# Kernel optimization log

Hardware: AMD Instinct MI355X
Metric: run time of the kernel (lower is better)

The kernel has to match this reference:

```python
"""Hybrid interleaved decoder trunk: 4 residual layers alternating two causal token mixers.

Layer i uses mixer (i mod 2): even layers use gated linear attention (GLA, chunked form,
low-rank data-dependent per-channel decay); odd layers use MoBA block-sparse softmax attention
(blocks of 256 keys, per-query top-3 fully-past blocks by q . mean(k) plus its own causal block,
QK-RMSNorm and full-head-dim rotary). Every mixer is followed by a dense squared-ReLU MLP.
Every sub-layer is pre-RMSNorm'd and adaLN-modulated (shift, scale, gate) from a per-sequence
conditioning vector c.

Inputs:  x (BATCH, SEQ, D_MODEL) f32, c (BATCH, D_MODEL) f32, positions (BATCH, SEQ) int32,
         plus per-layer parameters.
Output:  (BATCH, SEQ, D_MODEL)
"""
import jax, jax.numpy as jnp
from jax import lax
import numpy as np

D_MODEL = 1024
BATCH = 1
SEQ = 16384
DEPTH = 4

N_MIXERS = 2
EPS = 1e-6
GLA_HEADS = 4
GLA_DK = D_MODEL // 2 // GLA_HEADS
GLA_DV = D_MODEL // GLA_HEADS
GLA_GATE_RANK = 16
GLA_GATE_NORM = 16.0
GLA_CHUNK = 64
GLA_IN = 2 * GLA_HEADS * GLA_DK + 2 * GLA_HEADS * GLA_DV + GLA_GATE_RANK
MOBA_HEADS = 8
MOBA_HD = D_MODEL // MOBA_HEADS
MOBA_BLOCK = 256
MOBA_TOPK = 3
MOBA_QCHUNK = 64
MOBA_IN = 3 * MOBA_HEADS * MOBA_HD
ROPE_THETA = 10000.0
D_FF = 4 * D_MODEL
N_GLA_LAYERS = (DEPTH + 1) // 2
N_MOBA_LAYERS = DEPTH // 2


def rms_norm(t, g):
    tf = t.astype(jnp.float32)
    y = tf * lax.rsqrt(jnp.mean(tf * tf, axis=-1, keepdims=True) + EPS)
    return (y * g.astype(jnp.float32)).astype(t.dtype)


def rope(t, positions):
    half = t.shape[-1] // 2
    inv_freq = ROPE_THETA ** (-jnp.arange(half, dtype=jnp.float32) / half)
    ang = positions.astype(jnp.float32)[..., None] * inv_freq
    cos = jnp.cos(ang)[:, :, None, :]
    sin = jnp.sin(ang)[:, :, None, :]
    t1, t2 = t[..., :half], t[..., half:]
    return jnp.concatenate([t1 * cos - t2 * sin, t2 * cos + t1 * sin], axis=-1)


def gla_mixer(h, w_in, w_gate_up, b_gate, onorm_g, w_out):
    """Chunked gated linear attention: S_t = diag(a_t) S_{t-1} + k_t v_t^T, o_t = q_t S_t."""
    B, S, _ = h.shape
    H, DK, DV, L = GLA_HEADS, GLA_DK, GLA_DV, GLA_CHUNK
    NC = S // L
    f32 = jnp.float32
    splits = np.cumsum([H * DK, H * DK, H * DV, H * DV]).tolist()
    q, k, v, r, glr = jnp.split(h @ w_in, splits, axis=-1)
    g = jax.nn.log_sigmoid((glr @ w_gate_up + b_gate).astype(f32)) / GLA_GATE_NORM
    q = q.astype(f32).reshape(B, NC, L, H, DK) * (DK ** -0.5)
    k = k.astype(f32).reshape(B, NC, L, H, DK)
    v = v.astype(f32).reshape(B, NC, L, H, DV)
    G = jnp.cumsum(g.reshape(B, NC, L, H, DK), axis=2)
    G_last = G[:, :, -1]
    q_dec = q * jnp.exp(G)
    k_inv = k * jnp.exp(-G)
    causal = jnp.tril(jnp.ones((L, L), dtype=bool))
    A = jnp.where(causal, jnp.einsum('bnihd,bnjhd->bnhij', q_dec, k_inv), 0.0)
    o_intra = jnp.einsum('bnhij,bnjhv->bnihv', A, v)
    k_tail = k * jnp.exp(G_last[:, :, None] - G)
    U = jnp.einsum('bnjhd,bnjhv->bnhdv', k_tail, v)
    decay = jnp.exp(G_last)

    def step(state, inp):
        a, u = inp
        return a[..., None] * state + u, state

    _, states = lax.scan(step, jnp.zeros((B, H, DK, DV), f32),
                         (jnp.moveaxis(decay, 1, 0), jnp.moveaxis(U, 1, 0)))
    states = jnp.moveaxis(states, 0, 1)
    o_inter = jnp.einsum('bnihd,bnhdv->bnihv', q_dec, states)
    o = (o_intra + o_inter).reshape(B, S, H, DV)
    o = rms_norm(o, onorm_g).reshape(B, S, H * DV) * jax.nn.silu(r.astype(f32))
    return o.astype(h.dtype) @ w_out


def moba_mixer(h, positions, w_in, q_norm_g, k_norm_g, w_out):
    """MoBA: each query attends to its own block (causal) plus top-k fully-past blocks."""
    B, S, _ = h.shape
    H, HD, BS, C = MOBA_HEADS, MOBA_HD, MOBA_BLOCK, MOBA_QCHUNK
    f32 = jnp.float32
    q, k, v = jnp.split(h @ w_in, 3, axis=-1)
    q = rope(rms_norm(q.reshape(B, S, H, HD).astype(f32), q_norm_g), positions)
    k = rope(rms_norm(k.reshape(B, S, H, HD).astype(f32), k_norm_g), positions)
    v = v.reshape(B, S, H, HD).astype(f32)
    NB = -(-S // BS)
    Sp = NB * BS
    pad = ((0, 0), (0, Sp - S), (0, 0), (0, 0))
    q, k, v = jnp.pad(q, pad), jnp.pad(k, pad), jnp.pad(v, pad)
    k_blocks = k.reshape(B, NB, BS, H, HD).transpose(0, 3, 1, 2, 4)
    v_blocks = v.reshape(B, NB, BS, H, HD).transpose(0, 3, 1, 2, 4)
    k_mean = jnp.mean(k_blocks, axis=3)
    gate = jnp.einsum('bshd,bhnd->bshn', q, k_mean)
    own_blk = jnp.arange(Sp) // BS
    past = jnp.arange(NB)[None, :] < own_blk[:, None]
    gate = jnp.where(past[None, :, None, :], gate, -jnp.inf)
    topk = min(MOBA_TOPK, NB)
    _, sel = lax.top_k(gate, topk)
    valid = sel < own_blk[None, :, None, None]

    NQ = Sp // C

    def chunkify(t):
        return jnp.moveaxis(t.reshape(B, NQ, C, *t.shape[2:]), 1, 0)

    scale = HD ** -0.5
    b_idx = jnp.arange(B)[:, None, None, None]
    h_idx = jnp.arange(H)[None, None, :, None]
    q_off = jnp.arange(C)
    k_off = jnp.arange(BS)

    def attend(args):
        ci, qc, sc, vc = args
        s0 = ci * C
        start = (s0 // BS) * BS
        k_own = lax.dynamic_slice_in_dim(k, start, BS, axis=1)
        v_own = lax.dynamic_slice_in_dim(v, start, BS, axis=1)
        kg = k_blocks[b_idx, h_idx, sc]
        vg = v_blocks[b_idx, h_idx, sc]
        s_sel = jnp.einsum('bchd,bchjkd->bchjk', qc, kg) * scale
        s_sel = jnp.where(vc[..., None], s_sel, -jnp.inf).reshape(B, C, H, topk * BS)
        s_own = jnp.einsum('bchd,bkhd->bchk', qc, k_own) * scale
        causal = (start + k_off)[None, :] <= (s0 + q_off)[:, None]
        s_own = jnp.where(causal[None, :, None, :], s_own, -jnp.inf)
        p = jax.nn.softmax(jnp.concatenate([s_sel, s_own], axis=-1), axis=-1)
        p_sel = p[..., :topk * BS].reshape(B, C, H, topk, BS)
        p_own = p[..., topk * BS:]
        return (jnp.einsum('bchjk,bchjkd->bchd', p_sel, vg)
                + jnp.einsum('bchk,bkhd->bchd', p_own, v_own))

    out = lax.map(attend, (jnp.arange(NQ), chunkify(q), chunkify(sel), chunkify(valid)))
    out = jnp.moveaxis(out, 0, 1).reshape(B, Sp, H * HD)[:, :S]
    return out.astype(h.dtype) @ w_out


def sq_relu_mlp(h, w1, w2):
    return jnp.square(jax.nn.relu(h @ w1)) @ w2


def setup_inputs(seed: int = 0) -> dict:
    key = jax.random.key(seed)
    ks = jax.random.split(key, 20)
    D = D_MODEL
    nrm = lambda k, shape, fan_in: jax.random.normal(k, shape, jnp.float32) * (fan_in ** -0.5)
    x = jax.random.normal(ks[0], (BATCH, SEQ, D), jnp.float32)
    c = jax.random.normal(ks[1], (BATCH, D), jnp.float32)
    positions = jnp.broadcast_to(jnp.arange(SEQ, dtype=jnp.int32), (BATCH, SEQ))
    return {
        "x": x,
        "c": c,
        "positions": positions,
        "ada_w": nrm(ks[2], (DEPTH, D, 6 * D), D),
        "ada_b": 0.01 * jax.random.normal(ks[3], (DEPTH, 6 * D), jnp.float32),
        "norm_mix_g": 1.0 + 0.05 * jax.random.normal(ks[4], (DEPTH, D), jnp.float32),
        "norm_mlp_g": 1.0 + 0.05 * jax.random.normal(ks[5], (DEPTH, D), jnp.float32),
        "gla_w_in": nrm(ks[6], (N_GLA_LAYERS, D, GLA_IN), D),
        "gla_w_gate_up": nrm(ks[7], (N_GLA_LAYERS, GLA_GATE_RANK, GLA_HEADS * GLA_DK), GLA_GATE_RANK),
        "gla_b_gate": 0.01 * jax.random.normal(ks[8], (N_GLA_LAYERS, GLA_HEADS * GLA_DK), jnp.float32),
        "gla_onorm_g": 1.0 + 0.05 * jax.random.normal(ks[9], (N_GLA_LAYERS, GLA_DV), jnp.float32),
        "gla_w_out": nrm(ks[10], (N_GLA_LAYERS, GLA_HEADS * GLA_DV, D), GLA_HEADS * GLA_DV),
        "moba_w_in": nrm(ks[11], (N_MOBA_LAYERS, D, MOBA_IN), D),
        "moba_q_norm_g": 1.0 + 0.05 * jax.random.normal(ks[12], (N_MOBA_LAYERS, MOBA_HD), jnp.float32),
        "moba_k_norm_g": 1.0 + 0.05 * jax.random.normal(ks[13], (N_MOBA_LAYERS, MOBA_HD), jnp.float32),
        "moba_w_out": nrm(ks[14], (N_MOBA_LAYERS, MOBA_HEADS * MOBA_HD, D), MOBA_HEADS * MOBA_HD),
        "mlp_w1": nrm(ks[15], (DEPTH, D, D_FF), D),
        "mlp_w2": nrm(ks[16], (DEPTH, D_FF, D), D_FF),
    }


def reference(x, c, positions, ada_w, ada_b, norm_mix_g, norm_mlp_g,
              gla_w_in, gla_w_gate_up, gla_b_gate, gla_onorm_g, gla_w_out,
              moba_w_in, moba_q_norm_g, moba_k_norm_g, moba_w_out,
              mlp_w1, mlp_w2):
    c_act = jax.nn.silu(c)
    for i in range(DEPTH):
        mod = (c_act @ ada_w[i] + ada_b[i])[:, None, :]
        sh1, sc1, g1, sh2, sc2, g2 = jnp.split(mod, 6, axis=-1)
        h = rms_norm(x, norm_mix_g[i]) * (1 + sc1) + sh1
        j = i // N_MIXERS
        if i % N_MIXERS == 0:
            y = gla_mixer(h, gla_w_in[j], gla_w_gate_up[j], gla_b_gate[j],
                          gla_onorm_g[j], gla_w_out[j])
        else:
            y = moba_mixer(h, positions, moba_w_in[j], moba_q_norm_g[j],
                           moba_k_norm_g[j], moba_w_out[j])
        x = x + g1 * y
        h = rms_norm(x, norm_mlp_g[i]) * (1 + sc2) + sh2
        x = x + g2 * sq_relu_mlp(h, mlp_w1[i], mlp_w2[i])
    return x
```

## Files before the change

kernel.hip:

```cpp
#include <hip/hip_runtime.h>
#include <hip/hip_cooperative_groups.h>
#include <cstdio>
#include <cstdint>
#include <cmath>
namespace cg = cooperative_groups;
constexpr int D = 1024, S = 16384, DEPTH = 4, DFF = 4096;
constexpr int GLA_IN = 3088, MB_IN = 3072;
constexpr float EPS = 1e-6f;
#ifndef PROBE
#define PROBE 0
#endif
#ifndef TCAT
#define TCAT 0
#endif
#ifndef TBLK
#define TBLK 0
#endif
#define LAS __attribute__((address_space(3)))
#define GAS __attribute__((address_space(1)))
typedef unsigned short bf16_t;
typedef short bf16x8 __attribute__((ext_vector_type(8)));
typedef short s16x4 __attribute__((ext_vector_type(4)));
typedef float f32x4 __attribute__((ext_vector_type(4)));
typedef float f32x16 __attribute__((ext_vector_type(16)));
// ... 820 lines not shown
    for (int e = 0; e < 8; ++e) { g1[e] = g[8 * j + e] * gsc; g2[e] = g[64 + 8 * j + e] * gsc; a1[e] = 0.f; a2[e] = 0.f; }
#pragma unroll 2
    for (int it = 0; it < 8; ++it) {
        const int t = pm * 256 + (it * 8 + F.wave) * 4 + ts;
        bf16_t* p = QKV + (size_t)t * 3072 + which * 1024 + (h0 + hs) * 128 + 8 * j;
        const u32x4 ra = *(const u32x4*)p, rb = *(const u32x4*)(p + 64);
        const f32x4 c0 = *(const f32x4*)(COS + (size_t)t * 64 + 8 * j), c1 = *(const f32x4*)(COS + (size_t)t * 64 + 8 * j + 4);
        const f32x4 s0 = *(const f32x4*)(SIN + (size_t)t * 64 + 8 * j), s1 = *(const f32x4*)(SIN + (size_t)t * 64 + 8 * j + 4);
        float x1[8] = {bflo(ra.x), bfhi(ra.x), bflo(ra.y), bfhi(ra.y), bflo(ra.z), bfhi(ra.z), bflo(ra.w), bfhi(ra.w)};
        float x2[8] = {bflo(rb.x), bfhi(rb.x), bflo(rb.y), bfhi(rb.y), bflo(rb.z), bfhi(rb.z), bflo(rb.w), bfhi(rb.w)};
        const float cs[8] = {c0.x, c0.y, c0.z, c0.w, c1.x, c1.y, c1.z, c1.w};
        const float sn[8] = {s0.x, s0.y, s0.z, s0.w, s1.x, s1.y, s1.z, s1.w};
        float ss = 0.f;
#pragma unroll
        for (int e = 0; e < 8; ++e) ss += x1[e] * x1[e] + x2[e] * x2[e];
        ss += __shfl_xor(ss, 1); ss += __shfl_xor(ss, 2); ss += __shfl_xor(ss, 4);
        const float r = 1.0f / sqrtf(ss * (1.f / 128.f) + EPS);
        float o1[8], o2[8];
#pragma unroll
        for (int e = 0; e < 8; ++e) { const float y1 = x1[e] * r * g1[e], y2 = x2[e] * r * g2[e]; o1[e] = y1 * cs[e] - y2 * sn[e]; o2[e] = y2 * cs[e] + y1 * sn[e]; a1[e] += o1[e]; a2[e] += o2[e]; }
        u32x4 wa, wb;
        wa.x = cvtpk(o1[0], o1[1]); wa.y = cvtpk(o1[2], o1[3]); wa.z = cvtpk(o1[4], o1[5]); wa.w = cvtpk(o1[6], o1[7]);
        wb.x = cvtpk(o2[0], o2[1]); wb.y = cvtpk(o2[2], o2[3]); wb.z = cvtpk(o2[4], o2[5]); wb.w = cvtpk(o2[6], o2[7]);
        *(u32x4*)p = wa; *(u32x4*)(p + 64) = wb;
    }
    if (which) {
#pragma unroll
        for (int e = 0; e < 8; ++e) { a1[e] += __shfl_xor(a1[e], 16); a1[e] += __shfl_xor(a1[e], 32); a2[e] += __shfl_xor(a2[e], 16); a2[e] += __shfl_xor(a2[e], 32); }
        LAS float* red = (LAS float*)lds;
        if (ts == 0) {
#pragma unroll
            for (int e = 0; e < 8; ++e) { red[(F.wave * 2 + hs) * 128 + 8 * j + e] = a1[e]; red[(F.wave * 2 + hs) * 128 + 64 + 8 * j + e] = a2[e]; } }
        __syncthreads();
        if (F.tid < 256) { const int hh = F.tid >> 7, d = F.tid & 127; float s = 0.f;
#pragma unroll
            for (int w = 0; w < 8; ++w) s += red[(w * 2 + hh) * 128 + d];
            KMEAN[((size_t)(h0 + hh) * 64 + pm) * 128 + d] = s * (1.f / 256.f); }
        __syncthreads();
    }
}
__device__ __forceinline__ void moba_m1_tail(const Frame& F0, int G, int c, bf16_t* __restrict__ QKV, const float* __restrict__ COS, const float* __restrict__ SIN,
                                             const float* __restrict__ qg, const float* __restrict__ kg, float* __restrict__ KMEAN) {
    const Frame F = opaque(F0);
    pg8::StaticOrder So; So.init(S, 3072, G, c);
#pragma unroll 1
    for (int i = 0; i < 3; ++i) {
        pg8::Unit u; if (!So.next(i, u)) break;
        if (u.pn < 8) moba_m1_tile(F, u.pm, u.pn, QKV, COS, SIN, qg, kg, KMEAN);
    }
}
#define MB_INS(v, i) do { const float v_ = (v); const int i_ = (i); \
    const bool b0_ = v_ > v0 || (v_ == v0 && i_ < i0), b1_ = v_ > v1 || (v_ == v1 && i_ < i1), b2_ = v_ > v2 || (v_ == v2 && i_ < i2); \
    if (b0_) { v2 = v1; i2 = i1; v1 = v0; i1 = i0; v0 = v_; i0 = i_; } else if (b1_) { v2 = v1; i2 = i1; v1 = v_; i1 = i_; } else if (b2_) { v2 = v_; i2 = i_; } } while (0)
__device__ __forceinline__ void moba_m2(const Frame& F0, const bf16_t* __restrict__ QKV, const float* __restrict__ KMEAN, unsigned* __restrict__ gcnt, int* __restrict__ LIST) {
    const Frame F = opaque(F0);
    LAS unsigned char* lds = F.lds;
    LAS int* cntl = (LAS int*)lds;
    LAS float* kml = (LAS float*)(lds + 1024);
    const int h2 = F.lane >> 5, l31 = F.lane & 31, w = F.wave;
    for (int u = F.vcu; u < 512; u += F.G) {
        const int b = u >> 3, h = u & 7;
        if (b == 0) continue;
        if (F.tid < 64) cntl[F.tid] = 0;
#pragma unroll
        for (int k = 0; k < 4; ++k) { const int idx = F.tid + 512 * k, nr = idx >> 5, c4 = (idx & 31) * 4;
            if (nr < b) { const f32x4 v = *(const f32x4*)(KMEAN + ((size_t)h * 64 + nr) * 128 + c4); *(LAS f32x4*)(kml + nr * 132 + c4) = v; } }
        __syncthreads();
        const int t = b * 256 + 32 * w + l31;
        bf16x8 qf[8];
#pragma unroll
        for (int s = 0; s < 8; ++s) qf[s] = *(const bf16x8*)(QKV + (size_t)t * 3072 + h * 128 + 16 * s + 8 * h2);
        float v0 = -INFINITY, v1 = -INFINITY, v2 = -INFINITY; int i0 = 64, i1 = 64, i2 = 64;
#pragma unroll
        for (int nb = 0; nb < 2; ++nb) {
            if (nb == 1 && b <= 32) continue;
            f32x16 acc;
#pragma unroll
            for (int r = 0; r < 16; ++r) acc[r] = 0.f;
            const LAS float* kmp = kml + (32 * nb + l31) * 132 + 8 * h2;
#pragma unroll
            for (int s = 0; s < 8; ++s) {
                const f32x4 ka = *(const LAS f32x4*)(kmp + 16 * s), kb = *(const LAS f32x4*)(kmp + 16 * s + 4);
                u32x4 hi; hi.x = cvtpk(ka.x, ka.y); hi.y = cvtpk(ka.z, ka.w); hi.z = cvtpk(kb.x, kb.y); hi.w = cvtpk(kb.z, kb.w);
                u32x4 lo; lo.x = cvtpk(ka.x - bflo(hi.x), ka.y - bfhi(hi.x)); lo.y = cvtpk(ka.z - bflo(hi.y), ka.w - bfhi(hi.y));
                lo.z = cvtpk(kb.x - bflo(hi.z), kb.y - bfhi(hi.z)); lo.w = cvtpk(kb.z - bflo(hi.w), kb.w - bfhi(hi.w));
                acc = MFMA32(__builtin_bit_cast(bf16x8, hi), qf[s], acc);
                acc = MFMA32(__builtin_bit_cast(bf16x8, lo), qf[s], acc);
            }
#pragma unroll
            for (int r = 0; r < 16; ++r) { const int n = 32 * nb + crow(r, h2); const float gv = (n < b) ? acc[r] : -INFINITY; MB_INS(gv, n); }
        }
        { const float p0 = __shfl_xor(v0, 32), p1 = __shfl_xor(v1, 32), p2 = __shfl_xor(v2, 32); const int q0 = __shfl_xor(i0, 32), q1 = __shfl_xor(i1, 32), q2 = __shfl_xor(i2, 32);
          MB_INS(p0, q0); MB_INS(p1, q1); MB_INS(p2, q2); }
        int pos0 = 0, pos1 = 0, pos2 = 0;
        const bool e0 = (h2 == 0) && (v0 > -INFINITY), e1 = (h2 == 0) && (v1 > -INFINITY), e2 = (h2 == 0) && (v2 > -INFINITY);
        if (e0) pos0 = __hip_atomic_fetch_add(cntl + i0, 1, __ATOMIC_RELAXED, __HIP_MEMORY_SCOPE_WORKGROUP);
        if (e1) pos1 = __hip_atomic_fetch_add(cntl + i1, 1, __ATOMIC_RELAXED, __HIP_MEMORY_SCOPE_WORKGROUP);
        if (e2) pos2 = __hip_atomic_fetch_add(cntl + i2, 1, __ATOMIC_RELAXED, __HIP_MEMORY_SCOPE_WORKGROUP);
        __syncthreads();
        if (F.tid < 64) { const int c = cntl[F.tid]; int base = 0; if (c > 0) base = (int)__hip_atomic_fetch_add(gcnt + h * 64 + F.tid, (unsigned)c, __ATOMIC_RELAXED, __HIP_MEMORY_SCOPE_AGENT); cntl[64 + F.tid] = base; }
        __syncthreads();
        int* lst = LIST + (size_t)h * MB_LIST_H;
        if (e0) lst[mb_list_off(i0) + cntl[64 + i0] + pos0] = (t << 2) | 0;
        if (e1) lst[mb_list_off(i1) + cntl[64 + i1] + pos1] = (t << 2) | 1;
        if (e2) lst[mb_list_off(i2) + cntl[64 + i2] + pos2] = (t << 2) | 2;
        __syncthreads();
    }
}
constexpr int MB_HALF = 128 * 256;
__device__ __forceinline__ unsigned off_x(unsigned row, unsigned ch) { return 256u * row + 16u * (ch ^ (((row & 3) << 2) | ((row >> 2) & 3))); }
__device__ __forceinline__ void mb_decode(int v, const LAS int* pre, const unsigned* __restrict__ gcnt, int& h, int& n, int& count, int& lbase, bool& own) {
    if (v < 512) { n = v >> 3; h = v & 7; count = 256; lbase = 0; own = true; return; }
    const int x = v - 512; int lo_ = 0, hi_ = 511;
    while (lo_ < hi_) { const int mid = (lo_ + hi_) >> 1; if (pre[mid] > x) hi_ = mid; else lo_ = mid + 1; }
    const int hn = lo_; h = hn >> 6; n = hn & 63;
    const int tile = x - (hn ? pre[hn - 1] : 0);
    count = (int)gcnt[hn] - tile * 256; if (count > 256) count = 256;
    lbase = h * MB_LIST_H + mb_list_off(n) + tile * 256; own = false;
}
#define MB_STAGE(hh_, nn_, hf_, buf_) do { _Pragma("unroll") for (int k_ = 0; k_ < 4; ++k_) { const int pc_ = w * 4 + k_;               \
        const int r_ = 4 * pc_ + (F.lane >> 4); const int ch_ = (F.lane & 15) ^ (((r_ & 3) << 2) | ((r_ >> 2) & 3)); \
        const bf16_t* src_ = QKV + (size_t)((nn_) * 256 + (hf_) * 128 + r_) * 3072 + 1024 + (hh_) * 128 + 8 * ch_; \
        __builtin_amdgcn_global_load_lds((const unsigned*)src_, (LAS unsigned*)(lds + (buf_) * 2 * MB_HALF + pc_ * 1024), 16, 0, 0); \
        __builtin_amdgcn_global_load_lds((const unsigned*)(src_ + 1024), (LAS unsigned*)(lds + (buf_) * 2 * MB_HALF + MB_HALF + pc_ * 1024), 16, 0, 0); } } while (0)
#define MB_VMWAIT() asm volatile("s_waitcnt vmcnt(0)" ::: "memory")
#define MB_ENT(entv_, own_, nn_, cnt_, lb_) do { const int qi_ = 32 * w + l31; \
        if (own_) entv_ = (((nn_) * 256 + qi_) << 2) | 3; else entv_ = (qi_ < (cnt_)) ? LIST[(lb_) + qi_] : -1; } while (0)
#define MB_GATHER(entv_, qv_, nn_, hh_) do { \
        const int tq_ = (entv_ >= 0) ? (entv_ >> 2) : ((nn_) * 256); \
        _Pragma("unroll") for (int s_ = 0; s_ < 8; ++s_) qv_[s_] = *(const bf16x8*)(QKV + (size_t)tq_ * 3072 + (hh_) * 128 + 16 * s_ + 8 * h2); } while (0)
#define MB_COMPUTE(buf_, hf_, nkt_, own_) do { \
        const LAS unsigned char* kb_ = lds + (buf_) * 2 * MB_HALF + 256 * l31; \
        const LAS unsigned char* vb_ = lds + (buf_) * 2 * MB_HALF + MB_HALF + 256 * (4 * h2 + vq) + 8 * (vp & 1); \
        _Pragma("unroll 1") for (int kt_ = 0; kt_ < (nkt_); ++kt_) { \
            bf16x8 ka_[4]; \
            _Pragma("unroll") for (int s_ = 0; s_ < 4; ++s_) ka_[s_] = *(const LAS bf16x8*)(kb_ + kt_ * (32 * 256) + 16 * ((2 * s_ + h2) ^ fK)); \
            f32x16 acc_; _Pragma("unroll") for (int r_ = 0; r_ < 16; ++r_) acc_[r_] = 0.f; \
            _Pragma("unroll") for (int s_ = 0; s_ < 4; ++s_) acc_ = MFMA32(ka_[s_], qf[s_], acc_); \
            _Pragma("unroll") for (int s_ = 0; s_ < 4; ++s_) ka_[s_] = *(const LAS bf16x8*)(kb_ + kt_ * (32 * 256) + 16 * ((2 * (s_ + 4) + h2) ^ fK)); \
            _Pragma("unroll") for (int s_ = 0; s_ < 4; ++s_) acc_ = MFMA32(ka_[s_], qf[s_ + 4], acc_); \
            s16x4 vl0_[4], vh0_[4]; \
            _Pragma("unroll") for (int db_ = 0; db_ < 4; ++db_) { const LAS unsigned char* vp_ = vb_ + (kt_ * 32) * 256 + 64 * (db_ ^ vq); \
                vl0_[db_] = vtr(vp_ + 16 * (vj ^ h2)); vh0_[db_] = vtr(vp_ + 8 * 256 + 16 * (vj ^ (2 + h2))); } \
            float pr_[16]; \
            _Pragma("unroll") for (int r_ = 0; r_ < 16; ++r_) { float p_ = __builtin_amdgcn_exp2f(acc_[r_]); if ((own_) && (128 * (hf_) + 32 * kt_ + crow(r_, h2) > 32 * w + l31)) p_ = 0.f; pr_[r_] = p_; lsum += p_; } \
            { u32x4 pk_; pk_.x = cvtpk(pr_[0], pr_[1]); pk_.y = cvtpk(pr_[2], pr_[3]); pk_.z = cvtpk(pr_[4], pr_[5]); pk_.w = cvtpk(pr_[6], pr_[7]); \
              const bf16x8 pb_ = __builtin_bit_cast(bf16x8, pk_); \
              _Pragma("unroll") for (int db_ = 0; db_ < 4; ++db_) O[db_] = MFMA32(__builtin_shufflevector(vl0_[db_], vh0_[db_], 0, 1, 2, 3, 4, 5, 6, 7), pb_, O[db_]); } \
            _Pragma("unroll") for (int db_ = 0; db_ < 4; ++db_) { const LAS unsigned char* vp_ = vb_ + (kt_ * 32 + 16) * 256 + 64 * (db_ ^ vq); \
                vl0_[db_] = vtr(vp_ + 16 * (vj ^ h2)); vh0_[db_] = vtr(vp_ + 8 * 256 + 16 * (vj ^ (2 + h2))); } \
            { u32x4 pk_; pk_.x = cvtpk(pr_[8], pr_[9]); pk_.y = cvtpk(pr_[10], pr_[11]); pk_.z = cvtpk(pr_[12], pr_[13]); pk_.w = cvtpk(pr_[14], pr_[15]); \
              const bf16x8 pb_ = __builtin_bit_cast(bf16x8, pk_); \
              _Pragma("unroll") for (int db_ = 0; db_ < 4; ++db_) O[db_] = MFMA32(__builtin_shufflevector(vl0_[db_], vh0_[db_], 0, 1, 2, 3, 4, 5, 6, 7), pb_, O[db_]); } } } while (0)
__device__ __forceinline__ void moba_m3(const Frame& F0, const bf16_t* __restrict__ QKV, const unsigned* __restrict__ gcnt, const int* __restrict__ LIST,
                                        bf16_t* __restrict__ OPART01, bf16_t* __restrict__ OPART2, bf16_t* __restrict__ MIX, float* __restrict__ LPART) {
    const Frame F = opaque(F0);
    LAS unsigned char* lds = F.lds;
    LAS int* pre = (LAS int*)(lds + MB_PRE);
    const int h2 = F.lane >> 5, l31 = F.lane & 31, w = F.wave;
    const int fK = ((l31 & 3) << 2) | ((l31 >> 2) & 3);
    const int vq = (F.lane & 15) >> 2, vp = F.lane & 3, vj = 2 * ((F.lane >> 4) & 1) + (vp >> 1);
    { int v = ((int)gcnt[F.tid] + 255) >> 8; pre[F.tid] = v; __syncthreads();
#pragma unroll 1
      for (int o = 1; o < 512; o <<= 1) { const int add = (F.tid >= o) ? pre[F.tid - o] : 0; __syncthreads(); pre[F.tid] += add; __syncthreads(); } }
    const int total = 512 + pre[511];
    const int n_units = (total - F.vcu + F.G - 1) / F.G;
    if (n_units == 0) return;
#define MB_UNIT_V(it_) (F.vcu + (it_) * F.G)
    int h, n, count, lbase; bool own;
    mb_decode(MB_UNIT_V(0), pre, gcnt, h, n, count, lbase, own);
    int ent; bf16x8 qf[8];
    MB_ENT(ent, own, n, count, lbase);
    MB_GATHER(ent, qf, n, h);
    MB_STAGE(h, n, 0, 0);
    MB_VMWAIT();
    __syncthreads();
#pragma unroll 1
    for (int it = 0; it < n_units; ++it) {
        f32x16 O[4];
#pragma unroll
        for (int db = 0; db < 4; ++db)
#pragma unroll
            for (int r = 0; r < 16; ++r) O[db][r] = 0.f;
        float lsum = 0.f;
        MB_STAGE(h, n, 1, 1);
        { const int nkt = own ? ((w + 1 < 4) ? (w + 1) : 4) : 4; MB_COMPUTE(0, 0, nkt, own); }
        const bool more = (it + 1 < n_units);
        int h_n = h, n_n = n, count_n = count, lbase_n = lbase; bool own_n = own;
        int ent_n = -1;
        if (more) { mb_decode(MB_UNIT_V(it + 1), pre, gcnt, h_n, n_n, count_n, lbase_n, own_n); MB_ENT(ent_n, own_n, n_n, count_n, lbase_n); }
        MB_VMWAIT();
        __syncthreads();
        if (more) MB_STAGE(h_n, n_n, 0, 0);
        { const int nkt = own ? ((w >= 4) ? (w - 3) : 0) : 4; MB_COMPUTE(1, 1, nkt, own); }
        const int ent_c = ent, h_c = h;
        if (more) MB_GATHER(ent_n, qf, n_n, h_n);
        lsum += __shfl_xor(lsum, 32);
        if (ent_c >= 0 && h2 == 0) LPART[((size_t)(ent_c & 3) * S + (ent_c >> 2)) * 8 + h_c] = lsum;
        __syncthreads();
        {
            LAS unsigned char* ost = lds + MB_OST + w * MB_OSTW;
#pragma unroll
            for (int db = 0; db < 4; ++db)
#pragma unroll
                for (int g = 0; g < 4; ++g) { u32x2 o; o.x = cvtpk(O[db][4 * g + 0], O[db][4 * g + 1]); o.y = cvtpk(O[db][4 * g + 2], O[db][4 * g + 3]);
                    *(LAS u32x2*)(ost + l31 * 264 + 2 * (32 * db + 8 * g + 4 * h2)) = o; }
            asm volatile("s_waitcnt lgkmcnt(0)" ::: "memory");
#pragma unroll
            for (int i = 0; i < 8; ++i) {
                const int row = 4 * i + (F.lane >> 4), ch = F.lane & 15;
                const int er = __shfl(ent_c, row);
                const u32x4 v = *(const LAS u32x4*)(ost + row * 264 + 16 * ch);
                if (er >= 0) { const int sl = er & 3, tq = er >> 2;
                    bf16_t* dst = ((sl == 3) ? (MIX + (size_t)tq * D) : (sl == 2) ? (OPART2 + (size_t)tq * D) : (OPART01 + ((size_t)sl * S + tq) * D)) + h_c * 128 + 8 * ch;
                    *(u32x4*)dst = v; }
            }
        }
        if (more) { h = h_n; n = n_n; count = count_n; lbase = lbase_n; own = own_n; ent = ent_n; }
        MB_VMWAIT();
        __syncthreads();
    }
#undef MB_UNIT_V
}
__device__ __forceinline__ void moba_m4(const Frame& F0, const bf16_t* __restrict__ OPART01, const bf16_t* __restrict__ OPART2, const float* __restrict__ LPART, bf16_t* __restrict__ MIX) {
    const Frame F = opaque(F0);
    for (int it = F.vcu * NTHR + F.tid; it < S * 128; it += F.G * NTHR) {
        const int t = it >> 7, c8 = it & 127, h = c8 >> 4;
        const int nsel = (t >> 8) < 3 ? (t >> 8) : 3;
        const u32x4 m = *(const u32x4*)(MIX + (size_t)t * D + c8 * 8);
        float o[8] = {bflo(m.x), bfhi(m.x), bflo(m.y), bfhi(m.y), bflo(m.z), bfhi(m.z), bflo(m.w), bfhi(m.w)};
        float l = LPART[((size_t)3 * S + t) * 8 + h];
#pragma unroll
        for (int sl = 0; sl < 3; ++sl) {
            if (sl < nsel) {
                const u32x4 p = *(const u32x4*)(((sl == 2) ? (OPART2 + (size_t)t * D) : (OPART01 + ((size_t)sl * S + t) * D)) + c8 * 8);
                o[0] += bflo(p.x); o[1] += bfhi(p.x); o[2] += bflo(p.y); o[3] += bfhi(p.y); o[4] += bflo(p.z); o[5] += bfhi(p.z); o[6] += bflo(p.w); o[7] += bfhi(p.w);
                l += LPART[((size_t)sl * S + t) * 8 + h];
            }
        }
        const float inv = 1.f / l;
        u32x4 r; r.x = cvtpk(o[0] * inv, o[1] * inv); r.y = cvtpk(o[2] * inv, o[3] * inv); r.z = cvtpk(o[4] * inv, o[5] * inv); r.w = cvtpk(o[6] * inv, o[7] * inv);
        *(u32x4*)(MIX + (size_t)t * D + c8 * 8) = r;
    }
}
__device__ __forceinline__ float wave_max(float v) {
#pragma unroll
    for (int o = 1; o < 64; o <<= 1) v = fmaxf(v, __shfl_xor(v, o));
    return v;
}
__device__ __forceinline__ float logsigmoid_f(float x) { return fminf(x, 0.f) - log1pf(expf(-fabsf(x))); }
__global__ void nk_gla_gate(const float* __restrict__ glr, const float* __restrict__ wup, const float* __restrict__ bg, float* __restrict__ g) {
    const size_t idx = (size_t)blockIdx.x * blockDim.x + threadIdx.x;
    const int t = (int)(idx >> 9), j = (int)(idx & 511);
    float acc = bg[j];
#pragma unroll
    for (int r = 0; r < 16; ++r) acc += glr[(size_t)t * 16 + r] * wup[r * 512 + j];
    g[idx] = logsigmoid_f(acc) * (1.f / 16.f);
}
__global__ __launch_bounds__(256) void nk_gla_recur(const bf16_t* __restrict__ qkv, const float* __restrict__ g, float* __restrict__ o) {
    __shared__ float sq[16][128], sk[16][128], sa[16][128];
    const int h = blockIdx.x, tid = threadIdx.x;
    float St[128];
#pragma unroll
    for (int d = 0; d < 128; ++d) St[d] = 0.f;
    const float qs = 0.08838834764831845f;
    for (int t0 = 0; t0 < S; t0 += 16) {
        float vv[16];
#pragma unroll
        for (int tt = 0; tt < 16; ++tt) vv[tt] = bf2f(qkv[(size_t)(t0 + tt) * 3072 + 1024 + h * 256 + tid]);
#pragma unroll
        for (int i = 0; i < 8; ++i) {
            const int e = tid + i * 256, tok = e >> 7, d = e & 127;
            const bf16_t* row = qkv + (size_t)(t0 + tok) * 3072;
            sq[tok][d] = bf2f(row[h * 128 + d]) * qs;
            sk[tok][d] = bf2f(row[512 + h * 128 + d]);
            sa[tok][d] = expf(g[(size_t)(t0 + tok) * 512 + h * 128 + d]);
        }
        __syncthreads();
#pragma unroll 1
        for (int tt = 0; tt < 16; ++tt) {
            const float v = vv[0];
#pragma unroll
            for (int i = 0; i < 15; ++i) vv[i] = vv[i + 1];
            float acc = 0.f;
#pragma unroll
            for (int d = 0; d < 128; ++d) { St[d] = sa[tt][d] * St[d] + sk[tt][d] * v; acc += sq[tt][d] * St[d]; }
            o[(size_t)(t0 + tt) * D + h * 256 + tid] = acc;
        }
        __syncthreads();
    }
}
__global__ __launch_bounds__(256) void nk_gla_post(const float* __restrict__ o, const bf16_t* __restrict__ qkv, const float* __restrict__ og, bf16_t* __restrict__ mix) {
    const int w = blockIdx.x * 4 + (threadIdx.x >> 6), lane = threadIdx.x & 63;
    const int t = w >> 2, h = w & 3;
    f32x4 v = *(const f32x4*)(o + (size_t)t * D + h * 256 + lane * 4);
    const float ss = wave_sum(v.x * v.x + v.y * v.y + v.z * v.z + v.w * v.w);
    const float r = 1.0f / sqrtf(ss * (1.f / 256.f) + EPS);
    const f32x4 gg = *(const f32x4*)(og + lane * 4);
    const bf16_t* rp = qkv + (size_t)t * 3072 + 2048 + h * 256 + lane * 4;
    bf16_t* mp = mix + (size_t)t * D + h * 256 + lane * 4;
#pragma unroll
    for (int e = 0; e < 4; ++e) { const float rr = bf2f(rp[e]); const float y = v[e] * r * gg[e] * (rr / (1.f + expf(-rr))); mp[e] = (bf16_t)(cvtpk(y, 0.f) & 0xffffu); }
}
__global__ __launch_bounds__(256) void nk_moba_qk(bf16_t* __restrict__ qkv, const int* __restrict__ pos, const float* __restrict__ qg, const float* __restrict__ kg) {
    const int w = blockIdx.x * 4 + (threadIdx.x >> 6), lane = threadIdx.x & 63;
    const int t = w >> 4, which = (w >> 3) & 1, h = w & 7;
    bf16_t* p = qkv + (size_t)t * 3072 + which * 1024 + h * 128;
    const float* g = which ? kg : qg;
    float t1 = bf2f(p[lane]), t2 = bf2f(p[lane + 64]);
    const float ss = wave_sum(t1 * t1 + t2 * t2);
    const float r = 1.0f / sqrtf(ss * (1.f / 128.f) + EPS);
    t1 = t1 * r * g[lane]; t2 = t2 * r * g[lane + 64];
    const float inv_freq = (float)exp2(-(double)lane * (13.287712379549449 / 64.0));
    const float angf = (float)pos[t] * inv_freq;
    float cs, sn; sincos_acc((double)angf, sn, cs);
    p[lane] = (bf16_t)(cvtpk(t1 * cs - t2 * sn, 0.f) & 0xffffu);
    p[lane + 64] = (bf16_t)(cvtpk(t2 * cs + t1 * sn, 0.f) & 0xffffu);
}
__global__ __launch_bounds__(128) void nk_moba_kmean(const bf16_t* __restrict__ qkv, float* __restrict__ kmean) {
    const int h = blockIdx.x >> 6, n = blockIdx.x & 63, d = threadIdx.x;
    float acc = 0.f;
    for (int j = 0; j < 256; ++j) acc += bf2f(qkv[(size_t)(n * 256 + j) * 3072 + 1024 + h * 128 + d]);
    kmean[(size_t)blockIdx.x * 128 + d] = acc * (1.f / 256.f);
}
__global__ __launch_bounds__(64) void nk_moba_attn(const bf16_t* __restrict__ qkv, const float* __restrict__ kmean, bf16_t* __restrict__ out) {
    __shared__ float sq[128];
    __shared__ float sp[1024];
    __shared__ int skey[1024];
    const int t = blockIdx.x >> 3, h = blockIdx.x & 7, lane = threadIdx.x;
    const bf16_t* qp = qkv + (size_t)t * 3072 + h * 128;
    sq[lane] = bf2f(qp[lane]); sq[lane + 64] = bf2f(qp[lane + 64]);
    __syncthreads();
    const int own = t >> 8;
    float gate = -INFINITY;
    if (lane < own) {
        const float* km = kmean + ((size_t)h * 64 + lane) * 128;
        float a = 0.f;
        for (int d = 0; d < 128; ++d) a += sq[d] * km[d];
        gate = a;
    }
    int s0 = -1, s1 = -1, s2 = -1;
#pragma unroll
    for (int j = 0; j < 3; ++j) {
        const float m = wave_max(gate);
        int idx = -1;
        if (m > -INFINITY) { const unsigned long long b = __ballot(gate == m); idx = __ffsll((long long)b) - 1; }
        if (j == 0) s0 = idx; else if (j == 1) s1 = idx; else s2 = idx;
        if (lane == idx) gate = -INFINITY;
    }
    int nk = 0;
    if (s0 >= 0) { for (int i = lane; i < 256; i += 64) skey[nk + i] = s0 * 256 + i; nk += 256; }
    if (s1 >= 0) { for (int i = lane; i < 256; i += 64) skey[nk + i] = s1 * 256 + i; nk += 256; }
    if (s2 >= 0) { for (int i = lane; i < 256; i += 64) skey[nk + i] = s2 * 256 + i; nk += 256; }
    const int nown = t - own * 256 + 1;
    for (int i = lane; i < nown; i += 64) skey[nk + i] = own * 256 + i;
    nk += nown;
    __syncthreads();
    const float scale = 0.08838834764831845f;
    float mx = -INFINITY;
    for (int i = lane; i < nk; i += 64) {
        const bf16_t* kp = qkv + (size_t)skey[i] * 3072 + 1024 + h * 128;
        float a = 0.f;
        for (int d = 0; d < 128; d += 8) { const u32x4 kk = *(const u32x4*)(kp + d);
            a += sq[d] * bflo(kk.x) + sq[d + 1] * bfhi(kk.x) + sq[d + 2] * bflo(kk.y) + sq[d + 3] * bfhi(kk.y) + sq[d + 4] * bflo(kk.z) + sq[d + 5] * bfhi(kk.z) + sq[d + 6] * bflo(kk.w) + sq[d + 7] * bfhi(kk.w); }
        a *= scale; sp[i] = a; mx = fmaxf(mx, a);
    }
    mx = wave_max(mx);
    float sum = 0.f;
    for (int i = lane; i < nk; i += 64) { const float p = expf(sp[i] - mx); sp[i] = p; sum += p; }
    sum = wave_sum(sum);
    __syncthreads();
    float o0 = 0.f, o1 = 0.f;
    for (int i = 0; i < nk; ++i) {
        const bf16_t* vp = qkv + (size_t)skey[i] * 3072 + 2048 + h * 128;
        const float p = sp[i];
        o0 += p * bf2f(vp[lane]); o1 += p * bf2f(vp[lane + 64]);
    }
    const float inv = 1.f / sum;
    out[(size_t)t * D + h * 128 + lane] = (bf16_t)(cvtpk(o0 * inv, 0.f) & 0xffffu);
    out[(size_t)t * D + h * 128 + lane + 64] = (bf16_t)(cvtpk(o1 * inv, 0.f) & 0xffffu);
}
constexpr int PH_PER_LAYER = 10, PH_L0 = 2, N_PHASES = PH_L0 + DEPTH * PH_PER_LAYER;
__global__ void __launch_bounds__(NTHR, 2) mega(MegaArgs args) {
    extern __shared__ __attribute__((aligned(16))) unsigned char lds_raw[];
    Frame F;
    F.lds = (LAS unsigned char*)lds_raw;
    F.tid = threadIdx.x; F.lane = F.tid & 63; F.wave = __builtin_amdgcn_readfirstlane(F.tid >> 6);
    F.G = gridDim.x; { const int bx = blockIdx.x; F.vcu = (F.G % 8 == 0) ? (bx % 8) * (F.G / 8) + bx / 8 : bx; }
    volatile LAS unsigned* MISC = (volatile LAS unsigned*)(F.lds + MISC_OFF);
    unsigned char* ws = args.ws;
    unsigned* ctl = (unsigned*)(ws + WS_CTL);
    for (int u = F.tid; u < (LDS_BYTES - MISC_OFF) / 4; u += NTHR) ((LAS unsigned*)(F.lds + MISC_OFF))[u] = 0u;
    __syncthreads();
    XcdBarrier bar = xcd_barrier_post(ctl + CW_BAR, MISC + 8);
    const int lo = args.ph_lo, hi = args.ph_hi;
#define IN(k) (lo <= (k) && (k) < hi)
#define SEAM(k) do { if (lo <= (k) && (k) + 1 < hi) xcd_barrier(bar); } while (0)
    const float* mod = (const float*)(ws + WS_MOD);
    bf16_t* H = (bf16_t*)(ws + WS_H); bf16_t* MIX = (bf16_t*)(ws + WS_MIX); bf16_t* QKV = (bf16_t*)(ws + WS_QKV); bf16_t* HID = (bf16_t*)(ws + WS_HID);
    float* xout = args.out;
    bf16_t* XB = (bf16_t*)(ws + WS_XB);

    if (IN(0)) { p0_prologue(F, args); }
    if (lo < 0) cg::this_grid().sync();
    if (lo <= 0 && 1 < hi) xcd_barrier(bar);
    if (IN(1)) { norm_phase(F, args.in[0], args.in[5], mod + D, mod, H); }
    SEAM(1);
#pragma unroll 1
    for (int L = 0; L < DEPTH; ++L) {
        const int pb = PH_L0 + L * PH_PER_LAYER, j = L >> 1;
        const float* m = mod + (size_t)L * 6 * D;
        if (pb + PH_PER_LAYER <= lo || pb >= hi) continue;
        if ((L & 1) == 0) {
            if (IN(pb + 0)) {
                pg8::Gemm g{H, (const bf16_t*)(ws + WS_WGIN) + (size_t)j * 3072 * D, S, 3072, D}; pg8::StaticOrder So; So.init(S, 3072, F.G, (int)blockIdx.x);
                pg8::EpiBf16<0> E{QKV, 3072};
                pg8::gemm_phase<pg8::EpiBf16<0>, pg8::StaticOrder, true, true>(F.lds, g, So, E);
                glr_phase(F, H, (const bf16_t*)(ws + WS_WGLR) + (size_t)j * 16 * D, (float*)(ws + WS_GLR));
            }
            SEAM(pb + 0);
        } else {
            if (IN(pb + 0)) {
                pg8::Gemm g{H, (const bf16_t*)(ws + WS_WMIN) + (size_t)j * 3072 * D, S, 3072, D}; pg8::StaticOrder So; So.init(S, 3072, F.G, (int)blockIdx.x);
                pg8::EpiBf16<0> E{QKV, 3072};
                pg8::gemm_phase<pg8::EpiBf16<0>, pg8::StaticOrder, true, true>(F.lds, g, So, E);
                asm volatile("s_waitcnt vmcnt(0)" ::: "memory"); __syncthreads();
                moba_m1_tail(F, F.G, (int)blockIdx.x, QKV, (const float*)(args.ws + WS_COS), (const float*)(args.ws + WS_SIN), args.in[13] + (size_t)j * 128, args.in[14] + (size_t)j * 128, (float*)(args.ws + WS_KMEAN));
            }
            SEAM(pb + 0);
        }
        if ((L & 1) == 0) {
            unsigned char* ws = args.ws; asm volatile("" : "+s"(ws));
            const float* wupg = args.in[8] + (size_t)j * 16 * 512; const float* bgg = args.in[9] + (size_t)j * 512;
            if (IN(pb + 1)) gla_g1(F, QKV, (const float*)(ws + WS_GLR), wupg, bgg, (float*)(ws + WS_SBUF), (float*)(ws + WS_DG));
            SEAM(pb + 1);
            if (IN(pb + 2)) gla_g2(F, (float*)(ws + WS_SBUF), (const float*)(ws + WS_DG));
            SEAM(pb + 2);
            if (IN(pb + 3)) gla_g3(F, QKV, (const float*)(ws + WS_GLR), wupg, bgg, (const float*)(ws + WS_SBUF), args.in[10] + (size_t)j * 256, MIX);
            if (lo <= pb + 3 && pb + 5 < hi) xcd_barrier(bar);
        } else {
            unsigned char* ws = args.ws; asm volatile("" : "+s"(ws));
            unsigned* gcnt = (unsigned*)(ws + WS_CTL) + CW_MCNT + j * 512;
            if (IN(pb + 2)) moba_m2(F, QKV, (const float*)(ws + WS_KMEAN), gcnt, (int*)(ws + WS_LIST));
            SEAM(pb + 2);
            if (IN(pb + 3)) moba_m3(F, QKV, gcnt, (const int*)(ws + WS_LIST), (bf16_t*)xout, (bf16_t*)(ws + WS_AUX), MIX, (float*)(ws + WS_LPART));
            SEAM(pb + 3);
            if (IN(pb + 4)) moba_m4(F, (const bf16_t*)xout, (const bf16_t*)(ws + WS_AUX), (const float*)(ws + WS_LPART), MIX);
            SEAM(pb + 4);
        }
        if (IN(pb + 5)) {
            const bf16_t* wo = ((L & 1) == 0) ? (const bf16_t*)(ws + WS_WGOUT) + (size_t)j * D * D : (const bf16_t*)(ws + WS_WMOUT) + (size_t)j * D * D;
            pg8::Gemm g{MIX, wo, S, D, D}; pg8::StaticOrder So; So.init(S, D, F.G, (int)blockIdx.x);
            if (L == 0) {
                pg8::EpiResidNorm<true> E{args.in[0], XB, D, m + 2 * D, args.in[6] + (size_t)L * D, m + 4 * D, m + 3 * D, H, (float*)(ws + WS_XBUF), ctl + CW_SEAM + (2 * L) * SEAM_BANK, ctl + CW_TMO, EPS};
                pg8::gemm_phase<pg8::EpiResidNorm<true>, pg8::StaticOrder, false, true>(F.lds, g, So, E);
            } else {
                pg8::EpiResidNorm<false> E{XB, XB, D, m + 2 * D, args.in[6] + (size_t)L * D, m + 4 * D, m + 3 * D, H, (float*)(ws + WS_XBUF), ctl + CW_SEAM + (2 * L) * SEAM_BANK, ctl + CW_TMO, EPS};
                pg8::gemm_phase<pg8::EpiResidNorm<false>, pg8::StaticOrder, false, true>(F.lds, g, So, E);
            }
        }
        SEAM(pb + 5);
        if (IN(pb + 7)) {
            pg8::Gemm g{H, (const bf16_t*)(ws + WS_W1) + (size_t)L * DFF * D, S, DFF, D}; pg8::StaticOrder So; So.init(S, DFF, F.G, (int)blockIdx.x);
            pg8::EpiBf16<1> E{HID, DFF};
            pg8::gemm_phase<pg8::EpiBf16<1>, pg8::StaticOrder, true, true>(F.lds, g, So, E);
        }
        SEAM(pb + 7);
        if (IN(pb + 8)) {
            pg8::Gemm g{HID, (const bf16_t*)(ws + WS_W2) + (size_t)L * D * DFF, S, D, DFF}; pg8::StaticOrder So; So.init(S, D, F.G, (int)blockIdx.x);
            pg8::EpiResid E{XB, xout, D, m + 5 * D};
            if (L + 1 < DEPTH) {
                const float* mn = mod + (size_t)(L + 1) * 6 * D;
                pg8::EpiResidNorm<false> EN{XB, XB, D, m + 5 * D, args.in[5] + (size_t)(L + 1) * D, mn + D, mn, H, (float*)(ws + WS_XBUF), ctl + CW_SEAM + (2 * L + 1) * SEAM_BANK, ctl + CW_TMO, EPS};
                pg8::gemm_phase<pg8::EpiResidNorm<false>, pg8::StaticOrder, false, true>(F.lds, g, So, EN);
            } else
            pg8::gemm_phase<pg8::EpiResid, pg8::StaticOrder, false, true>(F.lds, g, So, E);
        }
        if (L + 1 < DEPTH) SEAM(pb + 8);
    }
#undef IN
#undef SEAM
}
static int g_grid = 0;
static void launch_mega(MegaArgs a, int lo, int hi, hipStream_t stream) {
    a.ph_lo = lo; a.ph_hi = hi;
    (void)hipMemsetAsync((char*)a.ws + WS_CTL + CW_BAR * 4, 0, XCD_BAR_WORDS * 4, stream);
    void* params[] = {&a};
    hipError_t e = hipLaunchCooperativeKernel((const void*)mega, dim3(g_grid), dim3(NTHR), params, LDS_BYTES, stream);
    if (e != hipSuccess) fprintf(stderr, "cooperative launch failed: %s (grid %d)\n", hipGetErrorString(e), g_grid);
}
extern "C" void kernel_launch(void* const* d_in, const int* in_sizes, int n_in, void* d_out, int out_size, void* d_ws, size_t ws_size, hipStream_t stream) {
    if (g_grid == 0) {
        int dev = 0, cus = 0, per_cu = 0;
        (void)hipGetDevice(&dev);
        (void)hipDeviceGetAttribute(&cus, hipDeviceAttributeMultiprocessorCount, dev);
        (void)hipFuncSetAttribute((const void*)mega, hipFuncAttributeMaxDynamicSharedMemorySize, LDS_BYTES);
        (void)hipOccupancyMaxActiveBlocksPerMultiprocessor(&per_cu, (const void*)mega, NTHR, LDS_BYTES);
        if (per_cu < 1) { fprintf(stderr, "occupancy query says %d blocks/CU\n", per_cu); per_cu = 1; }
        g_grid = cus;
        if (ws_size < WS_END || n_in != 18) { fprintf(stderr, "bad ws_size %zu / n_in %d\n", ws_size, n_in); g_grid = -1; }
    }
    if (g_grid < 0) return;
    (void)hipMemsetAsync((char*)d_ws + WS_CTL, 0, CTL_ZERO_BYTES, stream);
    MegaArgs a{};
    for (int i = 0; i < 18; ++i) a.in[i] = (const float*)d_in[i];
    a.out = (float*)d_out; a.ws = (unsigned char*)d_ws;
    launch_mega(a, 0, N_PHASES, stream);
}
```

Before: 2.506 ms.

## Split MoBA attention into past-block and own-block phases, fusing merge into own-block pass

The MoBA attention phase now runs in two passes. The first processes only the past-block units (units 512 and up) and writes partial outputs and row sums. The second processes the 512 own-causal-block units and merges the previously written partials directly in its epilogue, writing the normalized result to MIX. This removes the separate merge pass that re-read MIX and rewrote it, and drops the bf16 round trip of the own-block output. In exchange, the own-block work is serialized after a seam and may load-balance poorly, since 512 units are spread across the grid in a phase by themselves.

```diff
diff --git a/kernel.hip b/kernel.hip
--- a/kernel.hip
+++ b/kernel.hip
@@ -996,6 +996,7 @@
             { u32x4 pk_; pk_.x = cvtpk(pr_[8], pr_[9]); pk_.y = cvtpk(pr_[10], pr_[11]); pk_.z = cvtpk(pr_[12], pr_[13]); pk_.w = cvtpk(pr_[14], pr_[15]); \
               const bf16x8 pb_ = __builtin_bit_cast(bf16x8, pk_); \
               _Pragma("unroll") for (int db_ = 0; db_ < 4; ++db_) O[db_] = MFMA32(__builtin_shufflevector(vl0_[db_], vh0_[db_], 0, 1, 2, 3, 4, 5, 6, 7), pb_, O[db_]); } } } while (0)
+template <int MODE  >
 __device__ __forceinline__ void moba_m3(const Frame& F0, const bf16_t* __restrict__ QKV, const unsigned* __restrict__ gcnt, const int* __restrict__ LIST,
                                         bf16_t* __restrict__ OPART01, bf16_t* __restrict__ OPART2, bf16_t* __restrict__ MIX, float* __restrict__ LPART) {
     const Frame F = opaque(F0);
@@ -1008,9 +1009,10 @@
 #pragma unroll 1
       for (int o = 1; o < 512; o <<= 1) { const int add = (F.tid >= o) ? pre[F.tid - o] : 0; __syncthreads(); pre[F.tid] += add; __syncthreads(); } }
     const int total = 512 + pre[511];
-    const int n_units = (total - F.vcu + F.G - 1) / F.G;
-    if (n_units == 0) return;
-#define MB_UNIT_V(it_) (F.vcu + (it_) * F.G)
+    const int u_lo = MODE ? 0 : 512, u_hi = MODE ? 512 : total;
+    const int n_units = (u_hi - u_lo - F.vcu + F.G - 1) / F.G;
+    if (n_units <= 0) return;
+#define MB_UNIT_V(it_) (u_lo + F.vcu + (it_) * F.G)
     int h, n, count, lbase; bool own;
     mb_decode(MB_UNIT_V(0), pre, gcnt, h, n, count, lbase, own);
     int ent; bf16x8 qf[8];
@@ -1040,7 +1042,14 @@
         const int ent_c = ent, h_c = h;
         if (more) MB_GATHER(ent_n, qf, n_n, h_n);
         lsum += __shfl_xor(lsum, 32);
-        if (ent_c >= 0 && h2 == 0) LPART[((size_t)(ent_c & 3) * S + (ent_c >> 2)) * 8 + h_c] = lsum;
+        if (MODE == 0) { if (ent_c >= 0 && h2 == 0) LPART[((size_t)(ent_c & 3) * S + (ent_c >> 2)) * 8 + h_c] = lsum; }
+        float linv = 0.f;
+        if (MODE == 1) {
+            const int tq = ent_c >> 2, nsel = (tq >> 8) < 3 ? (tq >> 8) : 3; float lt = lsum;
+#pragma unroll
+            for (int sl = 0; sl < 3; ++sl) if (sl < nsel) lt += LPART[((size_t)sl * S + tq) * 8 + h_c];
+            linv = 1.f / lt;
+        }
         __syncthreads();
         {
             LAS unsigned char* ost = lds + MB_OST + w * MB_OSTW;
@@ -1055,9 +1064,21 @@
                 const int row = 4 * i + (F.lane >> 4), ch = F.lane & 15;
                 const int er = __shfl(ent_c, row);
                 const u32x4 v = *(const LAS u32x4*)(ost + row * 264 + 16 * ch);
-                if (er >= 0) { const int sl = er & 3, tq = er >> 2;
-                    bf16_t* dst = ((sl == 3) ? (MIX + (size_t)tq * D) : (sl == 2) ? (OPART2 + (size_t)tq * D) : (OPART01 + ((size_t)sl * S + tq) * D)) + h_c * 128 + 8 * ch;
-                    *(u32x4*)dst = v; }
+                if (MODE == 0) {
+                    if (er >= 0) { const int sl = er & 3, tq = er >> 2;
+                        bf16_t* dst = ((sl == 2) ? (OPART2 + (size_t)tq * D) : (OPART01 + ((size_t)sl * S + tq) * D)) + h_c * 128 + 8 * ch;
+                        *(u32x4*)dst = v; }
+                } else {
+                    const float li = __shfl(linv, row);
+                    const int tq = er >> 2, nsel = (tq >> 8) < 3 ? (tq >> 8) : 3;
+                    float o[8] = {bflo(v.x), bfhi(v.x), bflo(v.y), bfhi(v.y), bflo(v.z), bfhi(v.z), bflo(v.w), bfhi(v.w)};
+#pragma unroll
+                    for (int sl = 0; sl < 3; ++sl) if (sl < nsel) {
+                        const u32x4 p = *(const u32x4*)(((sl == 2) ? (OPART2 + (size_t)tq * D) : (OPART01 + ((size_t)sl * S + tq) * D)) + h_c * 128 + 8 * ch);
+                        o[0] += bflo(p.x); o[1] += bfhi(p.x); o[2] += bflo(p.y); o[3] += bfhi(p.y); o[4] += bflo(p.z); o[5] += bfhi(p.z); o[6] += bflo(p.w); o[7] += bfhi(p.w); }
+                    u32x4 r; r.x = cvtpk(o[0] * li, o[1] * li); r.y = cvtpk(o[2] * li, o[3] * li); r.z = cvtpk(o[4] * li, o[5] * li); r.w = cvtpk(o[6] * li, o[7] * li);
+                    *(u32x4*)(MIX + (size_t)tq * D + h_c * 128 + 8 * ch) = r;
+                }
             }
         }
         if (more) { h = h_n; n = n_n; count = count_n; lbase = lbase_n; own = own_n; ent = ent_n; }
@@ -1065,27 +1086,6 @@
         __syncthreads();
     }
 #undef MB_UNIT_V
-}
-__device__ __forceinline__ void moba_m4(const Frame& F0, const bf16_t* __restrict__ OPART01, const bf16_t* __restrict__ OPART2, const float* __restrict__ LPART, bf16_t* __restrict__ MIX) {
-    const Frame F = opaque(F0);
-    for (int it = F.vcu * NTHR + F.tid; it < S * 128; it += F.G * NTHR) {
-        const int t = it >> 7, c8 = it & 127, h = c8 >> 4;
-        const int nsel = (t >> 8) < 3 ? (t >> 8) : 3;
-        const u32x4 m = *(const u32x4*)(MIX + (size_t)t * D + c8 * 8);
-        float o[8] = {bflo(m.x), bfhi(m.x), bflo(m.y), bfhi(m.y), bflo(m.z), bfhi(m.z), bflo(m.w), bfhi(m.w)};
-        float l = LPART[((size_t)3 * S + t) * 8 + h];
-#pragma unroll
-        for (int sl = 0; sl < 3; ++sl) {
-            if (sl < nsel) {
-                const u32x4 p = *(const u32x4*)(((sl == 2) ? (OPART2 + (size_t)t * D) : (OPART01 + ((size_t)sl * S + t) * D)) + c8 * 8);
-                o[0] += bflo(p.x); o[1] += bfhi(p.x); o[2] += bflo(p.y); o[3] += bfhi(p.y); o[4] += bflo(p.z); o[5] += bfhi(p.z); o[6] += bflo(p.w); o[7] += bfhi(p.w);
-                l += LPART[((size_t)sl * S + t) * 8 + h];
-            }
-        }
-        const float inv = 1.f / l;
-        u32x4 r; r.x = cvtpk(o[0] * inv, o[1] * inv); r.y = cvtpk(o[2] * inv, o[3] * inv); r.z = cvtpk(o[4] * inv, o[5] * inv); r.w = cvtpk(o[6] * inv, o[7] * inv);
-        *(u32x4*)(MIX + (size_t)t * D + c8 * 8) = r;
-    }
 }
 __device__ __forceinline__ float wave_max(float v) {
 #pragma unroll
@@ -1287,9 +1287,9 @@
             unsigned* gcnt = (unsigned*)(ws + WS_CTL) + CW_MCNT + j * 512;
             if (IN(pb + 2)) moba_m2(F, QKV, (const float*)(ws + WS_KMEAN), gcnt, (int*)(ws + WS_LIST));
             SEAM(pb + 2);
-            if (IN(pb + 3)) moba_m3(F, QKV, gcnt, (const int*)(ws + WS_LIST), (bf16_t*)xout, (bf16_t*)(ws + WS_AUX), MIX, (float*)(ws + WS_LPART));
+            if (IN(pb + 3)) moba_m3<0>(F, QKV, gcnt, (const int*)(ws + WS_LIST), (bf16_t*)xout, (bf16_t*)(ws + WS_AUX), MIX, (float*)(ws + WS_LPART));
             SEAM(pb + 3);
-            if (IN(pb + 4)) moba_m4(F, (const bf16_t*)xout, (const bf16_t*)(ws + WS_AUX), (const float*)(ws + WS_LPART), MIX);
+            if (IN(pb + 4)) moba_m3<1>(F, QKV, gcnt, (const int*)(ws + WS_LIST), (bf16_t*)xout, (bf16_t*)(ws + WS_AUX), MIX, (float*)(ws + WS_LPART));
             SEAM(pb + 4);
         }
         if (IN(pb + 5)) {
```

Measured after the change: 2.455 ms. -2.1%, faster.
